# Kernel optimization log

Measured on AMD Instinct MI355X. Metric: run time of the kernel, lower is better.

## Reference

```python
"""Hybrid bidirectional encoder trunk: DEPTH interleaved layers (GLA linear attention / dilated sliding-window attention),
macaron SwiGLU pair, memory cross-attention, T5 relative bias, RMSNorm pre-norm. Applied with the same weights to two
request groups.
Inputs: x_prompt (BATCH, SEQ, D_MODEL), x_sample (DEC_BATCH, DEC_SEQ, D_MODEL), mem_prompt (BATCH, 256, D_MODEL),
mem_sample (DEC_BATCH, 256, D_MODEL), then weights.
Outputs: (y_prompt (BATCH, SEQ, D_MODEL), y_sample (DEC_BATCH, DEC_SEQ, D_MODEL)).
"""
import jax, jax.numpy as jnp
from jax import lax
import numpy as np

D_MODEL = 1024
BATCH = 2
SEQ = 8192
DEPTH = 2
DEC_BATCH = 1
DEC_SEQ = 16384

MEM_LEN = 256
D_FF = 2816
EPS = 1e-6
N_MIXERS = 2
GLA_HEADS = 4
GLA_DK = D_MODEL // 2 // GLA_HEADS
GLA_DV = D_MODEL // GLA_HEADS
GLA_RANK = 16
GLA_TAU = 16.0
GLA_CHUNK = 64
GLA_IN = 2 * GLA_HEADS * GLA_DK + 2 * GLA_HEADS * GLA_DV + 2 * GLA_RANK
DIL_GROUPS = ((128, 1), (512, 4), (2048, 16))
N_DIL = len(DIL_GROUPS)
DIL_HEADS = 16
DIL_HD = D_MODEL // DIL_HEADS
DIL_QKV = 3 * N_DIL * DIL_HEADS * DIL_HD
NUM_BUCKETS = 32
MAX_DISTANCE = 1024
X_HEADS = 4
X_HD = D_MODEL // X_HEADS
N_A = (DEPTH + 1) // 2
N_B = DEPTH // 2
NEG = -1e30


def rmsnorm(x, g):
    xf = x.astype(jnp.float32)
    y = xf * lax.rsqrt(jnp.mean(xf * xf, axis=-1, keepdims=True) + EPS)
    return (y * g.astype(jnp.float32)).astype(x.dtype)


def swiglu(x, w_in, w_out):
    a, b = jnp.split(x @ w_in, 2, axis=-1)
    return (jax.nn.silu(a) * b) @ w_out


def t5_bucket(rel):
    half = NUM_BUCKETS // 2
    max_exact = half // 2
    ret = (rel > 0).astype(np.int32) * half
    n = np.abs(rel)
    large = max_exact + (np.log(np.maximum(n, 1) / max_exact) / np.log(MAX_DISTANCE / max_exact) * (half - max_exact)).astype(np.int32)
    large = np.minimum(large, half - 1)
    return (ret + np.where(n < max_exact, n, large)).astype(np.int32)


def gla_scan(q, k, v, g):
    B, H, S, DK = q.shape
    DV = v.shape[-1]
    n = S // GLA_CHUNK
    causal = np.tril(np.ones((GLA_CHUNK, GLA_CHUNK), dtype=bool))

    def chunks(t):
        return jnp.moveaxis(t.reshape(B, H, n, GLA_CHUNK, t.shape[-1]), 2, 0)

    def step(state, inp):
        qc, kc, vc, gc = inp
        b = jnp.cumsum(gc, axis=2)
        inter = jnp.einsum('bhck,bhkv->bhcv', qc * jnp.exp(b), state)
        diff = b[:, :, :, None, :] - b[:, :, None, :, :]
        decay = jnp.exp(jnp.where(causal[:, :, None], diff, -jnp.inf))
        att = jnp.einsum('bhijk,bhjk->bhij', qc[:, :, :, None, :] * decay, kc)
        intra = jnp.einsum('bhij,bhjv->bhiv', att, vc)
        b_last = b[:, :, -1:, :]
        new_state = jnp.exp(b_last[:, :, 0, :])[..., None] * state + jnp.einsum('bhck,bhcv->bhkv', kc * jnp.exp(b_last - b), vc)
        return new_state, inter + intra

    state0 = jnp.zeros((B, H, DK, DV), jnp.float32)
    _, out = lax.scan(step, state0, (chunks(q), chunks(k), chunks(v), chunks(g)))
    return jnp.moveaxis(out, 0, 2).reshape(B, H, S, DV)


def gla_mixer(h, w_in, wg_f, bg_f, wg_b, bg_b, g_norm, w_out):
    B, S, _ = h.shape
    dq = GLA_HEADS * GLA_DK
    dv = GLA_HEADS * GLA_DV
    proj = h @ w_in
    q, k, v, r, zf, zb = jnp.split(proj, [dq, 2 * dq, 2 * dq + dv, 2 * dq + 2 * dv, 2 * dq + 2 * dv + GLA_RANK], axis=-1)

    def heads(t, d):
        return t.reshape(B, S, GLA_HEADS, d).transpose(0, 2, 1, 3).astype(jnp.float32)

    def log_gate(z, wg, bg):
        return heads(jax.nn.log_sigmoid((z @ wg + bg).astype(jnp.float32)) / GLA_TAU, GLA_DK)

    q = heads(q, GLA_DK) * (GLA_DK ** -0.5)
    k = heads(k, GLA_DK)
    v = heads(v, GLA_DV)
    gf = log_gate(zf, wg_f, bg_f)
    gb = log_gate(zb, wg_b, bg_b)
    flip = lambda t: jnp.flip(t, axis=2)
    o = gla_scan(q, k, v, gf) + flip(gla_scan(flip(q), flip(k), flip(v), flip(gb)))
    o = o.transpose(0, 2, 1, 3)
    o = o * lax.rsqrt(jnp.mean(o * o, axis=-1, keepdims=True) + EPS) * g_norm.reshape(GLA_HEADS, GLA_DV).astype(jnp.float32)
    o = o.reshape(B, S, dv).astype(h.dtype) * jax.nn.silu(r)
    return o @ w_out


def dilated_group(q, k, v, r, n_side, bias_cols):
    B, S, H, D = q.shape
    L = S // r
    W = n_side
    nb = -(-L // W)
    Lp = nb * W
    N = B * r

    def sub(t):
        return t.reshape(B, L, r, H, D).transpose(0, 2, 1, 3, 4).reshape(N, L, H, D)

    qs, ks, vs = sub(q), sub(k), sub(v)
    qb = jnp.pad(qs, ((0, 0), (0, Lp - L), (0, 0), (0, 0))).reshape(N, nb, W, H, D)

    def band(t):
        tp = jnp.pad(t, ((0, 0), (W, Lp - L + W), (0, 0), (0, 0))).reshape(N, nb + 2, W, H, D)
        return jnp.concatenate([tp[:, :-2], tp[:, 1:-1], tp[:, 2:]], axis=2)

    kb, vb = band(ks), band(vs)
    rel = np.arange(3 * W)[None, :] - W - np.arange(W)[:, None]
    key_pos = np.arange(nb)[:, None] * W - W + np.arange(3 * W)[None, :]
    mask = (np.abs(rel) <= W)[None] & ((key_pos >= 0) & (key_pos < L))[:, None, :]
    bias = jnp.transpose(bias_cols[t5_bucket(rel * r)], (2, 0, 1)).astype(jnp.float32)
    s = jnp.einsum('nbqhd,nbkhd->nbhqk', qb, kb).astype(jnp.float32) * (D ** -0.5) + bias
    s = jnp.where(mask[None, :, None], s, NEG)
    mx = jnp.max(s, axis=-1, keepdims=True)
    p = jnp.exp(s - mx)
    l = jnp.sum(p, axis=-1, keepdims=True)
    o = jnp.einsum('nbhqk,nbkhd->nbqhd', p, vb.astype(jnp.float32))
    o = o / jnp.moveaxis(l[..., 0], 2, 3)[..., None]
    lse = jnp.moveaxis((mx + jnp.log(l))[..., 0], 2, 3)

    def unsub(t):
        rest = t.shape[3:]
        t = t.reshape((N, Lp) + rest)[:, :L]
        return jnp.swapaxes(t.reshape((B, r, L) + rest), 1, 2).reshape((B, S) + rest)

    return unsub(o), unsub(lse)


def dilated_mixer(h, w_qkv, w_out, rel_bias):
    B, S, _ = h.shape
    qkv = (h @ w_qkv).reshape(B, S, 3, N_DIL, DIL_HEADS, DIL_HD)
    outs, lses = [], []
    for g, (window, r) in enumerate(DIL_GROUPS):
        o, lse = dilated_group(qkv[:, :, 0, g], qkv[:, :, 1, g], qkv[:, :, 2, g], r, window // (2 * r),
                               rel_bias[:, g * DIL_HEADS:(g + 1) * DIL_HEADS])
        outs.append(o)
        lses.append(lse)
    wts = jax.nn.softmax(jnp.stack(lses), axis=0)
    o = jnp.sum(wts[..., None] * jnp.stack(outs), axis=0)
    return o.reshape(B, S, D_MODEL).astype(h.dtype) @ w_out


def cross_attn(h, m, w_q, w_kv, w_o):
    B, S, _ = h.shape
    M = m.shape[1]
    q = (h @ w_q).reshape(B, S, X_HEADS, X_HD)
    kv = (m @ w_kv).reshape(B, M, 2, X_HEADS, X_HD)
    s = jnp.einsum('bqhd,bkhd->bhqk', q, kv[:, :, 0]).astype(jnp.float32) * (X_HD ** -0.5)
    p = jax.nn.softmax(s, axis=-1)
    o = jnp.einsum('bhqk,bkhd->bqhd', p, kv[:, :, 1].astype(jnp.float32))
    return o.reshape(B, S, D_MODEL).astype(h.dtype) @ w_o


def trunk(x, mem, rel_bias, norm_ffn1, ffn1_in, ffn1_out, norm_mix, gla_w_in, gla_wg_f, gla_bg_f, gla_wg_b, gla_bg_b,
          gla_norm, gla_w_out, dil_w_qkv, dil_w_out, norm_cross, norm_mem, cross_w_q, cross_w_kv, cross_w_o,
          norm_ffn2, ffn2_in, ffn2_out, norm_final):
    for i in range(DEPTH):
        x = x + 0.5 * swiglu(rmsnorm(x, norm_ffn1[i]), ffn1_in[i], ffn1_out[i])
        h = rmsnorm(x, norm_mix[i])
        j = i // N_MIXERS
        if i % N_MIXERS == 0:
            x = x + gla_mixer(h, gla_w_in[j], gla_wg_f[j], gla_bg_f[j], gla_wg_b[j], gla_bg_b[j], gla_norm[j], gla_w_out[j])
        else:
            x = x + dilated_mixer(h, dil_w_qkv[j], dil_w_out[j], rel_bias)
        x = x + cross_attn(rmsnorm(x, norm_cross[i]), rmsnorm(mem, norm_mem[i]), cross_w_q[i], cross_w_kv[i], cross_w_o[i])
        x = x + 0.5 * swiglu(rmsnorm(x, norm_ffn2[i]), ffn2_in[i], ffn2_out[i])
    return rmsnorm(x, norm_final)


def setup_inputs(seed: int = 0) -> dict:
    key = jax.random.key(seed)
    ks = jax.random.split(key, 32)
    f32 = jnp.float32

    def w(k, shape, fan_in):
        return jax.random.normal(k, shape, f32) * (fan_in ** -0.5)

    def gain(k, shape):
        return 1.0 + 0.05 * jax.random.normal(k, shape, f32)

    D = D_MODEL
    return {
        'x_prompt': jax.random.normal(ks[0], (BATCH, SEQ, D), f32),
        'x_sample': jax.random.normal(ks[1], (DEC_BATCH, DEC_SEQ, D), f32),
        'mem_prompt': jax.random.normal(ks[2], (BATCH, MEM_LEN, D), f32),
        'mem_sample': jax.random.normal(ks[3], (DEC_BATCH, MEM_LEN, D), f32),
        'rel_bias': 0.1 * jax.random.normal(ks[4], (NUM_BUCKETS, N_DIL * DIL_HEADS), f32),
        'norm_ffn1': gain(ks[5], (DEPTH, D)),
        'ffn1_in': w(ks[6], (DEPTH, D, 2 * D_FF), D),
        'ffn1_out': w(ks[7], (DEPTH, D_FF, D), D_FF),
        'norm_mix': gain(ks[8], (DEPTH, D)),
        'gla_w_in': w(ks[9], (N_A, D, GLA_IN), D),
        'gla_wg_f': w(ks[10], (N_A, GLA_RANK, GLA_HEADS * GLA_DK), GLA_RANK),
        'gla_bg_f': 0.1 * jax.random.normal(ks[11], (N_A, GLA_HEADS * GLA_DK), f32),
        'gla_wg_b': w(ks[12], (N_A, GLA_RANK, GLA_HEADS * GLA_DK), GLA_RANK),
        'gla_bg_b': 0.1 * jax.random.normal(ks[13], (N_A, GLA_HEADS * GLA_DK), f32),
        'gla_norm': gain(ks[14], (N_A, GLA_HEADS * GLA_DV)),
        'gla_w_out': w(ks[15], (N_A, GLA_HEADS * GLA_DV, D), GLA_HEADS * GLA_DV),
        'dil_w_qkv': w(ks[16], (N_B, D, DIL_QKV), D),
        'dil_w_out': w(ks[17], (N_B, DIL_HEADS * DIL_HD, D), DIL_HEADS * DIL_HD),
        'norm_cross': gain(ks[18], (DEPTH, D)),
        'norm_mem': gain(ks[19], (DEPTH, D)),
        'cross_w_q': w(ks[20], (DEPTH, D, D), D),
        'cross_w_kv': w(ks[21], (DEPTH, D, 2 * D), D),
        'cross_w_o': w(ks[22], (DEPTH, D, D), D),
        'norm_ffn2': gain(ks[23], (DEPTH, D)),
        'ffn2_in': w(ks[24], (DEPTH, D, 2 * D_FF), D),
        'ffn2_out': w(ks[25], (DEPTH, D_FF, D), D_FF),
        'norm_final': gain(ks[26], (D,)),
    }


def reference(x_prompt, x_sample, mem_prompt, mem_sample, rel_bias, norm_ffn1, ffn1_in, ffn1_out, norm_mix,
              gla_w_in, gla_wg_f, gla_bg_f, gla_wg_b, gla_bg_b, gla_norm, gla_w_out, dil_w_qkv, dil_w_out,
              norm_cross, norm_mem, cross_w_q, cross_w_kv, cross_w_o, norm_ffn2, ffn2_in, ffn2_out, norm_final):
    y_prompt = trunk(x_prompt, mem_prompt, rel_bias, norm_ffn1, ffn1_in, ffn1_out, norm_mix, gla_w_in, gla_wg_f,
                     gla_bg_f, gla_wg_b, gla_bg_b, gla_norm, gla_w_out, dil_w_qkv, dil_w_out, norm_cross, norm_mem,
                     cross_w_q, cross_w_kv, cross_w_o, norm_ffn2, ffn2_in, ffn2_out, norm_final)
    y_sample = trunk(x_sample, mem_sample, rel_bias, norm_ffn1, ffn1_in, ffn1_out, norm_mix, gla_w_in, gla_wg_f,
                     gla_bg_f, gla_wg_b, gla_bg_b, gla_norm, gla_w_out, dil_w_qkv, dil_w_out, norm_cross, norm_mem,
                     cross_w_q, cross_w_kv, cross_w_o, norm_ffn2, ffn2_in, ffn2_out, norm_final)
    return (y_prompt, y_sample)
```

## Files before the change

kernel.hip:

```cpp
#include <hip/hip_runtime.h>
#include <hip/hip_cooperative_groups.h>
#include <cstdio>
#include <cstdint>
namespace cg = cooperative_groups;

#define LAS __attribute__((address_space(3)))
typedef unsigned short bf16_t;
typedef short bf16x8 __attribute__((ext_vector_type(8)));
typedef short bf16x4 __attribute__((ext_vector_type(4)));
typedef float f32x4 __attribute__((ext_vector_type(4)));
typedef float f32x2 __attribute__((ext_vector_type(2)));
typedef unsigned u32x4 __attribute__((ext_vector_type(4)));
typedef unsigned u32x2 __attribute__((ext_vector_type(2)));

#ifndef OPMASK
#define OPMASK 0xFFFFFFFFu
#endif
#define EN(o) ((OPMASK >> (o)) & 1u)
#ifndef PROBE_REP
#define PROBE_REP 0u
#endif
#ifndef PROBE_SYNC
#define PROBE_SYNC 0
#endif
constexpr int T = 32768, DM = 1024, DFF = 2816;
constexpr float EPS = 1e-6f;
constexpr int BM = 256, BK = 64, HALF = 128, HTB = HALF * BK * 2, STAGE_BYTES = 8 * HTB, NXCD = 8, WGM = 8;
constexpr int LDS_X = STAGE_BYTES;
constexpr int LDS_BYTES = 160 * 1024;
constexpr int LDS_CTL = LDS_BYTES - 64;

constexpr size_t E_FFN1_IN = 0, E_FFN1_OUT = 5767168, E_FFN2_IN = 8650752, E_FFN2_OUT = 14417920, E_CQ = 17301504, E_CKV = 18350080,
                 E_CO = 20447232, E_MIX_IN = 21495808, E_MIX_OUT = 30932992, E_GT = 31981568, E_HM = 35127296, E_WEND = 38273024;
constexpr size_t OFF_XB = E_WEND * 2, OFF_PART = OFF_XB + (size_t)T * DM * 2, OFF_BTAB = OFF_PART + (size_t)T * 16, OFF_STAGE = OFF_BTAB + 32768;
constexpr size_t ST_HID = 0, ST_MEMN = 184549376, ST_KV = 186122240;
constexpr size_t ST_ABUF = 0, ST_QK = 67108864, ST_GG = 83886080, ST_VV = 117440512, ST_OF = 134217728, ST_OB = 167772160, ST_SLOC = 201326592, ST_DVEC = 209715200;
constexpr size_t ST_QKG = 67108864, ST_VTG = 167772160;
constexpr size_t OFF_CTL = OFF_STAGE + 218103808;
constexpr size_t CTL_BYTES = 16384;
constexpr size_t WS_NEED = OFF_CTL + CTL_BYTES;

struct Params {
    const float* in[27];
    float* X;
    unsigned char* ws;
    int ph_lo, ph_hi;
};

__device__ __forceinline__ unsigned cvt_pk_bf16(float lo, float hi) { unsigned r; asm volatile("v_cvt_pk_bf16_f32 %0, %1, %2" : "=v"(r) : "v"(lo), "v"(hi)); return r; }
__device__ __forceinline__ float bf2f(bf16_t b) { return __uint_as_float(((unsigned)b) << 16); }
__device__ __forceinline__ bf16_t f2bf(float f) { return (bf16_t)(cvt_pk_bf16(f, 0.f) & 0xffffu); }

__host__ __device__ __forceinline__ int lds_byte(int r, int c) { const int st = (r >> 4) * 2 + (c >> 5), rr = r & 15, cc = c & 31, ob = rr * 64 + cc * 2; return st * 1024 + (ob ^ (((ob >> 9) & 1) << 5)); }
__host__ __device__ __forceinline__ void stage_rc(int b, int& R, int& C) { const int st = b / 1024, sb = b % 1024, swz = sb ^ (((sb >> 9) & 1) << 5); R = (st >> 1) * 16 + swz / 64; C = (st & 1) * 32 + (swz % 64) / 2; }
__host__ __device__ __forceinline__ int perm32(int rho) { const int n = rho >> 4, i = rho & 15; return 8 * (i >> 2) + 4 * n + (i & 3); }

struct Unit { int pm, pn, b; const char* a; const char* bt; };

__device__ __forceinline__ int dil_token0(int n0, int r) {
    const int sb = n0 < 8192 ? 0 : (n0 < 16384 ? 8192 : 16384), S = n0 < 16384 ? 8192 : 16384, L = S / r;
    const int c = (n0 - sb) / L, l0 = (n0 - sb) % L;
    return sb + l0 * r + c;
}

struct Sched {
    const char* A; const char* Bt;
    int a_tile, b_tile, a_batch, b_batch, seqB;
    int nM, nN, nB, G, c, mode, r;
    __device__ __forceinline__ bool next(int i, Unit& u) const {
        const int per = nM * nN; const long tot = (long)per * nB;
        const long L = (long)i * G + c; if (L >= tot) return false;
        int b = (int)(L / per); int wgid = (int)(L % per);
        { const int q = per / NXCD, rr = per % NXCD, xcd = wgid % NXCD, off = wgid / NXCD; wgid = (xcd < rr ? xcd * (q + 1) : rr * (q + 1) + (xcd - rr) * q) + off; }
        const int nig = WGM * nN, gid = wgid / nig, fm = gid * WGM, gsz = (nM - fm) < WGM ? (nM - fm) : WGM;
        u.pm = fm + ((wgid % nig) % gsz); u.pn = (wgid % nig) / gsz; u.b = b;
        const char* a = A + (long)b * a_batch; const char* bt = Bt + (long)b * b_batch;
        if (mode == 2) a += (long)dil_token0(u.pm * 256, r) * (DM * 2); else a += (long)u.pm * a_tile;
        if (mode == 3) bt += (long)dil_token0(u.pn * 256, r) * (DM * 2); else bt += (long)u.pn * b_tile;
        if (mode == 1) { const int s = u.pm < 32 ? 0 : (u.pm < 64 ? 1 : 2); bt += (long)s * seqB; }
        u.a = a; u.bt = bt; return true;
    }
};


typedef unsigned long long u64_t;
__device__ __forceinline__ float ldsys_f(const float* p) { return __hip_atomic_load(p, __ATOMIC_RELAXED, __HIP_MEMORY_SCOPE_SYSTEM); }
__device__ __forceinline__ bf16_t ldsys_h(const bf16_t* p) { return __hip_atomic_load(p, __ATOMIC_RELAXED, __HIP_MEMORY_SCOPE_SYSTEM); }
__device__ __forceinline__ u32x2 ld_sys8(const void* p) {
    const u64_t a = __hip_atomic_load((const u64_t*)p, __ATOMIC_RELAXED, __HIP_MEMORY_SCOPE_SYSTEM); return (u32x2){(unsigned)a, (unsigned)(a >> 32)};
}
__device__ __forceinline__ u32x4 ld_sys16u(const void* p) {
    const u64_t* q = (const u64_t*)p;
    const u64_t a = __hip_atomic_load(q, __ATOMIC_RELAXED, __HIP_MEMORY_SCOPE_SYSTEM), b = __hip_atomic_load(q + 1, __ATOMIC_RELAXED, __HIP_MEMORY_SCOPE_SYSTEM);
    return (u32x4){(unsigned)a, (unsigned)(a >> 32), (unsigned)b, (unsigned)(b >> 32)};
}
__device__ __forceinline__ bf16x8 ld_sys16(const void* p) { return __builtin_bit_cast(bf16x8, ld_sys16u(p)); }
__device__ __forceinline__ f32x4 ld_sys16f(const void* p) { return __builtin_bit_cast(f32x4, ld_sys16u(p)); }

__device__ __forceinline__ float rstd_of(const float* part, int row) {
    const f32x4 p = ld_sys16f(part + (size_t)row * 4);
    return rsqrtf(((p[0] + p[1]) + (p[2] + p[3])) * (1.0f / 1024.0f) + EPS);
}


__device__ __forceinline__ void rstd8(const float* part, int row0, float (&rs)[8]) {
    f32x4 pp[8];
#pragma unroll
    for (int i = 0; i < 8; ++i) pp[i] = ld_sys16f(part + (size_t)(row0 + (i >> 2) * 128 + (i & 3) * 16) * 4);
#pragma unroll
    for (int i = 0; i < 8; ++i) rs[i] = rsqrtf(((pp[i][0] + pp[i][1]) + (pp[i][2] + pp[i][3])) * (1.0f / 1024.0f) + EPS);
}

#define LBAR() do { asm volatile("s_waitcnt lgkmcnt(0)" ::: "memory"); __builtin_amdgcn_s_barrier(); asm volatile("" ::: "memory"); } while (0)

struct EpiPlain {
    bf16_t* O; int ldc; int bstride;
    __device__ __forceinline__ void operator()(const f32x4 (&acc)[2][2][4][2], const Unit& u, int wr, int wc, int fr, int fq) const {
        bf16_t* base = O + (long)u.b * bstride;
#pragma unroll
        for (int ai = 0; ai < 2; ++ai)
#pragma unroll
            for (int m = 0; m < 4; ++m) { const int row = u.pm * 256 + ai * 128 + wr * 64 + m * 16 + fr;
#pragma unroll
                for (int bj = 0; bj < 2; ++bj) { const int col = u.pn * 256 + bj * 128 + wc * 32 + 8 * fq;
                    const f32x4 v0 = acc[ai][bj][m][0], v1 = acc[ai][bj][m][1];
                    u32x4 w; w.x = cvt_pk_bf16(v0[0], v0[1]); w.y = cvt_pk_bf16(v0[2], v0[3]); w.z = cvt_pk_bf16(v1[0], v1[1]); w.w = cvt_pk_bf16(v1[2], v1[3]);
                    *(u32x4*)(base + (long)row * ldc + col) = w; } }
    }
};
struct EpiSwiGLU {
    bf16_t* H; const float* part;
    __device__ __forceinline__ void operator()(const f32x4 (&acc)[2][2][4][2], const Unit& u, int wr, int wc, int fr, int fq) const {
        float rs8[8]; rstd8(part, u.pm * 256 + wr * 64 + fr, rs8);
#pragma unroll
        for (int ai = 0; ai < 2; ++ai)
#pragma unroll
            for (int m = 0; m < 4; ++m) { const int row = u.pm * 256 + ai * 128 + wr * 64 + m * 16 + fr; const float rs = rs8[ai * 4 + m];
                float h[8];
#pragma unroll
                for (int n = 0; n < 2; ++n)
#pragma unroll
                    for (int j = 0; j < 4; ++j) { const float a = acc[ai][0][m][n][j] * rs, b = acc[ai][1][m][n][j] * rs; h[n * 4 + j] = a * b / (1.0f + __expf(-a)); }
                u32x4 w; w.x = cvt_pk_bf16(h[0], h[1]); w.y = cvt_pk_bf16(h[2], h[3]); w.z = cvt_pk_bf16(h[4], h[5]); w.w = cvt_pk_bf16(h[6], h[7]);
                *(u32x4*)(H + (long)row * DFF + u.pn * 128 + wc * 32 + 8 * fq) = w; }
    }
};
struct EpiResid {
    float* X; bf16_t* XB; float* part; float scale; LAS float* xt;
    __device__ __forceinline__ void operator()(const f32x4 (&acc)[2][2][4][2], const Unit& u, int wr, int wc, int fr, int fq) const {
#pragma unroll
        for (int ai = 0; ai < 2; ++ai)
#pragma unroll
            for (int m = 0; m < 4; ++m) { const int rl = ai * 128 + wr * 64 + m * 16 + fr; const long row = (long)u.pm * 256 + rl; float ss = 0.f;
#pragma unroll
                for (int bj = 0; bj < 2; ++bj) { const int col = u.pn * 256 + bj * 128 + wc * 32 + 8 * fq;
                    float* xp = X + row * DM + col;
                    f32x4 x0 = *(const f32x4*)xp, x1 = *(const f32x4*)(xp + 4);
                    x0 += acc[ai][bj][m][0] * scale; x1 += acc[ai][bj][m][1] * scale;
                    *(f32x4*)xp = x0; *(f32x4*)(xp + 4) = x1;
                    u32x4 w; w.x = cvt_pk_bf16(x0[0], x0[1]); w.y = cvt_pk_bf16(x0[2], x0[3]); w.z = cvt_pk_bf16(x1[0], x1[1]); w.w = cvt_pk_bf16(x1[2], x1[3]);
                    *(u32x4*)(XB + row * DM + col) = w;
                    ss += (x0[0] * x0[0] + x0[1] * x0[1]) + (x0[2] * x0[2] + x0[3] * x0[3]) + (x1[0] * x1[0] + x1[1] * x1[1]) + (x1[2] * x1[2] + x1[3] * x1[3]); }
                ss += __shfl_xor(ss, 16); ss += __shfl_xor(ss, 32);
                if (fq == 0) xt[rl * 4 + wc] = ss;
                asm volatile("" ::: "memory"); }
        LBAR();
        const int lane = fq * 16 + fr;
        if (lane < 32) { const int q = wc * 32 + lane, rl = (q >> 6) * 128 + wr * 64 + (q & 63);
            const f32x4 s = *(const LAS f32x4*)(xt + rl * 4);
            part[((size_t)u.pm * 256 + rl) * 4 + u.pn] = (s[0] + s[1]) + (s[2] + s[3]); }
    }
};
struct EpiGlaProj {
    bf16_t* QK; float* GG; bf16_t* VV; bf16_t* AB; const float* part; const float* bgf; const float* bgb; int h;
    __device__ __forceinline__ void operator()(const f32x4 (&acc)[2][2][4][2], const Unit& u, int wr, int wc, int fr, int fq) const {
        float rs8[8]; rstd8(part, u.pm * 256 + wr * 64 + fr, rs8);
#pragma unroll
        for (int ai = 0; ai < 2; ++ai)
#pragma unroll
            for (int m = 0; m < 4; ++m) { const long row = (long)u.pm * 256 + ai * 128 + wr * 64 + m * 16 + fr; const float rs = rs8[ai * 4 + m];
#pragma unroll
                for (int bj = 0; bj < 2; ++bj) { const int col = bj * 128 + wc * 32 + 8 * fq;
                    f32x4 v0 = acc[ai][bj][m][0] * rs, v1 = acc[ai][bj][m][1] * rs;
                    if (u.pn == 1) {
                        const float* bp = (bj == 0 ? bgf : bgb) + h * 128 + wc * 32 + 8 * fq;
                        const f32x4 b0 = *(const f32x4*)bp, b1 = *(const f32x4*)(bp + 4);
#pragma unroll
                        for (int j = 0; j < 4; ++j) { float z = v0[j] + b0[j]; v0[j] = (fminf(z, 0.f) - log1pf(__expf(-fabsf(z)))) * (1.0f / 16.0f);
                                                      z = v1[j] + b1[j]; v1[j] = (fminf(z, 0.f) - log1pf(__expf(-fabsf(z)))) * (1.0f / 16.0f); }
                        float* gp = GG + row * 256 + col; *(f32x4*)gp = v0; *(f32x4*)(gp + 4) = v1;
                    } else {
                        if (u.pn == 3) {
#pragma unroll
                            for (int j = 0; j < 4; ++j) { v0[j] = v0[j] / (1.0f + __expf(-v0[j])); v1[j] = v1[j] / (1.0f + __expf(-v1[j])); } }
                        u32x4 w; w.x = cvt_pk_bf16(v0[0], v0[1]); w.y = cvt_pk_bf16(v0[2], v0[3]); w.z = cvt_pk_bf16(v1[0], v1[1]); w.w = cvt_pk_bf16(v1[2], v1[3]);
                        bf16_t* dst = u.pn == 0 ? QK + row * 256 + col : (u.pn == 2 ? VV + row * 256 + col : AB + row * DM + h * 256 + col);
                        *(u32x4*)dst = w; } } }
    }
};
struct EpiDilQK {
    bf16_t* O; const float* part; int r;
    __device__ __forceinline__ void operator()(const f32x4 (&acc)[2][2][4][2], const Unit& u, int wr, int wc, int fr, int fq) const {
        const int tok0 = dil_token0(u.pm * 256, r);
        float rs8[8];
        { f32x4 pp[8];
#pragma unroll
          for (int i = 0; i < 8; ++i) pp[i] = ld_sys16f(part + (size_t)(tok0 + ((i >> 2) * 128 + wr * 64 + (i & 3) * 16 + fr) * r) * 4);
#pragma unroll
          for (int i = 0; i < 8; ++i) rs8[i] = rsqrtf(((pp[i][0] + pp[i][1]) + (pp[i][2] + pp[i][3])) * (1.0f / 1024.0f) + EPS); }
#pragma unroll
        for (int ai = 0; ai < 2; ++ai)
#pragma unroll
            for (int m = 0; m < 4; ++m) { const int rl = ai * 128 + wr * 64 + m * 16 + fr; const long row = (long)u.pm * 256 + rl; const float rs = rs8[ai * 4 + m];
#pragma unroll
                for (int bj = 0; bj < 2; ++bj) { const int col = u.pn * 256 + bj * 128 + wc * 32 + 8 * fq;
                    const f32x4 v0 = acc[ai][bj][m][0] * rs, v1 = acc[ai][bj][m][1] * rs;
                    u32x4 w; w.x = cvt_pk_bf16(v0[0], v0[1]); w.y = cvt_pk_bf16(v0[2], v0[3]); w.z = cvt_pk_bf16(v1[0], v1[1]); w.w = cvt_pk_bf16(v1[2], v1[3]);
                    *(u32x4*)(O + row * 512 + col) = w; }
                asm volatile("" ::: "memory"); }
    }
};
struct EpiDilVT {
    bf16_t* O; const float* part; int r;
    __device__ __forceinline__ void operator()(const f32x4 (&acc)[2][2][4][2], const Unit& u, int wr, int wc, int fr, int fq) const {
        const int tok0 = dil_token0(u.pn * 256, r);
#pragma unroll
        for (int bj = 0; bj < 2; ++bj) { const int cl = bj * 128 + wc * 32 + 8 * fq; float rs[8];
#pragma unroll
            for (int j = 0; j < 8; ++j) rs[j] = rstd_of(part, tok0 + (cl + j) * r);
#pragma unroll
            for (int ai = 0; ai < 2; ++ai)
#pragma unroll
                for (int m = 0; m < 4; ++m) { const int row = ai * 128 + wr * 64 + m * 16 + fr;
                    const f32x4 v0 = acc[ai][bj][m][0], v1 = acc[ai][bj][m][1];
                    u32x4 w; w.x = cvt_pk_bf16(v0[0] * rs[0], v0[1] * rs[1]); w.y = cvt_pk_bf16(v0[2] * rs[2], v0[3] * rs[3]);
                    w.z = cvt_pk_bf16(v1[0] * rs[4], v1[1] * rs[5]); w.w = cvt_pk_bf16(v1[2] * rs[6], v1[3] * rs[7]);
                    *(u32x4*)(O + (long)row * T + u.pn * 256 + cl) = w;
                    asm volatile("" ::: "memory"); } }
    }
};
struct EpiScores {
    bf16_t* P; const float* part; LAS f32x2* xt;
    __device__ __forceinline__ void operator()(const f32x4 (&acc)[2][2][4][2], const Unit& u, int wr, int wc, int fr, int fq) const {
        float rs8[8]; rstd8(part, u.pm * 256 + wr * 64 + fr, rs8);
#pragma unroll
        for (int ai = 0; ai < 2; ++ai)
#pragma unroll
            for (int m = 0; m < 4; ++m) { const int rl = ai * 128 + wr * 64 + m * 16 + fr; const float r_ = rs8[ai * 4 + m];
                float mx = -3.0e38f;
#pragma unroll
                for (int bj = 0; bj < 2; ++bj)
#pragma unroll
                    for (int n = 0; n < 2; ++n)
#pragma unroll
                        for (int j = 0; j < 4; ++j) mx = fmaxf(mx, acc[ai][bj][m][n][j] * r_);
                mx = fmaxf(mx, __shfl_xor(mx, 16)); mx = fmaxf(mx, __shfl_xor(mx, 32));
                float l = 0.f;
#pragma unroll
                for (int bj = 0; bj < 2; ++bj)
#pragma unroll
                    for (int n = 0; n < 2; ++n)
#pragma unroll
                        for (int j = 0; j < 4; ++j) l += __expf(acc[ai][bj][m][n][j] * r_ - mx);
                l += __shfl_xor(l, 16); l += __shfl_xor(l, 32);
                if (fq == 0) xt[rl * 4 + wc] = (f32x2){mx, l};
                asm volatile("" ::: "memory"); }
        LBAR();
#pragma unroll
        for (int ai = 0; ai < 2; ++ai)
#pragma unroll
            for (int m = 0; m < 4; ++m) { const int rl = ai * 128 + wr * 64 + m * 16 + fr; const long row = (long)u.pm * 256 + rl; const float r_ = rs8[ai * 4 + m];
                const f32x2 a = xt[rl * 4 + 0], b = xt[rl * 4 + 1], c = xt[rl * 4 + 2], d = xt[rl * 4 + 3];
                const float M = fmaxf(fmaxf(a.x, b.x), fmaxf(c.x, d.x));
                const float Ls = a.y * __expf(a.x - M) + b.y * __expf(b.x - M) + c.y * __expf(c.x - M) + d.y * __expf(d.x - M);
                const float inv = 1.0f / Ls;
#pragma unroll
                for (int bj = 0; bj < 2; ++bj) { const int col = u.pn * 256 + bj * 128 + wc * 32 + 8 * fq; float p[8];
#pragma unroll
                    for (int n = 0; n < 2; ++n)
#pragma unroll
                        for (int j = 0; j < 4; ++j) p[n * 4 + j] = __expf(acc[ai][bj][m][n][j] * r_ - M) * inv;
                    u32x4 w; w.x = cvt_pk_bf16(p[0], p[1]); w.y = cvt_pk_bf16(p[2], p[3]); w.z = cvt_pk_bf16(p[4], p[5]); w.w = cvt_pk_bf16(p[6], p[7]);
                    *(u32x4*)(P + row * DM + col) = w; }
                asm volatile("" ::: "memory"); }
    }
};


struct EpiAny {
    int kind;
// ... 166 lines not shown
    const int i2 = tid & 31;
#pragma unroll
    for (int t = 0; t < NT; ++t) if (t < nvalid) {
#pragma unroll
        for (int jj = 0; jj < 4; ++jj) { const int j = (tid >> 5) + 16 * jj; const float a = tile[t * 4160 + (2 * i2) * 65 + j], b = tile[t * 4160 + (2 * i2 + 1) * 65 + j];
            *(unsigned*)(dst + (size_t)(dr0[t] + j) * ld_dst + k0[t] + 2 * i2) = cvt_pk_bf16(a, b); }
    }
    __syncthreads();
}
__device__ __forceinline__ int map_row(int kind, int n0, float& scale) {
    scale = 1.0f;
    if (EN(23) && kind == 1) { if (n0 < DFF) return (n0 / 128) * 256 + (n0 % 128); const int j = n0 - DFF; return (j / 128) * 256 + 128 + (j % 128); }
    if (EN(24) && kind == 2) {
        if (n0 < 512) { scale = 0.08838834764831845f; return (n0 / 128) * 1024 + (n0 % 128); }
        if (n0 < 1024) { const int j = n0 - 512; return (j / 128) * 1024 + 128 + (j % 128); }
        if (n0 < 2048) { const int j = n0 - 1024; return (j / 256) * 1024 + 512 + (j % 256); }
        const int j = n0 - 2048; return (j / 256) * 1024 + 768 + (j % 256);
    }
    if (EN(25) && kind == 3) { const int tg = n0 / 1024, h = (n0 % 1024) / 64, t = tg / 3, g = tg % 3, hc = h >> 2, hl = h & 3;
        if (t == 0) scale = 0.125f;
        if (t < 2) return hc * 2304 + g * 512 + t * 256 + hl * 64;
        return hc * 2304 + 1536 + g * 256 + hl * 64; }
    return n0;
}
__device__ __forceinline__ void conv_weight(const float* src, int K, int N, int ld_src, bf16_t* dst, const float* gain, int kind, LAS float* tile, int& rot) {
    constexpr int NT = 4;
    const int nk = K / 64, nn = N / 64, tot = nk * nn, G = gridDim.x;
    for (int t0 = (int)((blockIdx.x + G - (rot % G)) % G); t0 < tot; t0 += G * NT) {
        int k0[NT], n0[NT], dr0[NT]; float sc[NT]; int nvalid = 0;
#pragma unroll
        for (int j = 0; j < NT; ++j) { const int t = t0 + j * G; const bool ok = t < tot; const int tt = ok ? t : t0; const int kt = tt % nk, ntile = tt / nk;
            k0[j] = kt * 64; n0[j] = ntile * 64; dr0[j] = map_row(kind, ntile * 64, sc[j]); nvalid += ok ? 1 : 0; }
        conv_tiles<NT>(src, ld_src, k0, n0, dst, K, dr0, gain, sc, nvalid, tile);
    }
    rot += tot;
}
__device__ __forceinline__ const float* x_in_row(const Params& p, int t) { return t < 16384 ? p.in[0] + (size_t)t * DM : p.in[1] + (size_t)(t - 16384) * DM; }

__device__ __forceinline__ void phase_prologue(const Params& p, int layer, LAS unsigned char* lds) {
    unsigned char* ws = p.ws; bf16_t* WB = (bf16_t*)ws; LAS float* tile = (LAS float*)lds;
    int tid = threadIdx.x; asm volatile("" : "+v"(tid)); const int lane = tid & 63, wid = tid >> 6, nwv = gridDim.x * 8, gw = blockIdx.x * 8 + wid;
    int rot = 0;
    conv_weight(p.in[6] + (size_t)layer * DM * 2 * DFF, DM, 2 * DFF, 2 * DFF, WB + E_FFN1_IN, p.in[5] + layer * DM, 1, tile, rot);
    conv_weight(p.in[7] + (size_t)layer * DFF * DM, DFF, DM, DM, WB + E_FFN1_OUT, nullptr, 0, tile, rot);
    conv_weight(p.in[24] + (size_t)layer * DM * 2 * DFF, DM, 2 * DFF, 2 * DFF, WB + E_FFN2_IN, p.in[23] + layer * DM, 1, tile, rot);
    conv_weight(p.in[25] + (size_t)layer * DFF * DM, DFF, DM, DM, WB + E_FFN2_OUT, nullptr, 0, tile, rot);
    conv_weight(p.in[21] + (size_t)layer * DM * 2048, DM, 2048, 2048, WB + E_CKV, nullptr, 0, tile, rot);
    conv_weight(p.in[22] + (size_t)layer * DM * DM, DM, DM, DM, WB + E_CO, nullptr, 0, tile, rot);
    if (layer == 0) {
        conv_weight(p.in[9], DM, 3072, 3104, WB + E_MIX_IN, p.in[8], 2, tile, rot);
        conv_weight(p.in[15], DM, DM, DM, WB + E_MIX_OUT, nullptr, 0, tile, rot);
        for (size_t idx = (size_t)blockIdx.x * 512 + tid; idx < (size_t)2 * 512 * 1024; idx += (size_t)gridDim.x * 512) {
            const int c = (int)(idx & 1023), n = (int)((idx >> 10) & 511), dir = (int)(idx >> 19);
            const float* wi = p.in[9] + (size_t)c * 3104 + 3072 + dir * 16; const float* wg = (dir ? p.in[12] : p.in[10]) + n;
            float s = 0.f;
#pragma unroll
            for (int r = 0; r < 16; ++r) s += wi[r] * wg[r * 512];
            s *= p.in[8][c];
            WB[E_MIX_IN + (size_t)((n >> 7) * 1024 + 256 + dir * 128 + (n & 127)) * DM + c] = f2bf(s);
        }
    } else {
        conv_weight(p.in[16], DM, 9216, 9216, WB + E_MIX_IN, p.in[8] + DM, 3, tile, rot);
        conv_weight(p.in[17], DM, DM, DM, WB + E_MIX_OUT, nullptr, 0, tile, rot);
    }
    { const float* src = p.in[20] + (size_t)layer * DM * DM; const float* g = p.in[18] + layer * DM;
      for (size_t idx = ((size_t)blockIdx.x * 512 + tid) * 4; idx < (size_t)DM * DM; idx += (size_t)gridDim.x * 512 * 4) {
          const f32x4 v = *(const f32x4*)(src + idx); const float s = g[idx >> 10] * 0.0625f;
          u32x2 w; w.x = cvt_pk_bf16(v[0] * s, v[1] * s); w.y = cvt_pk_bf16(v[2] * s, v[3] * s);
          *(u32x2*)(WB + E_CQ + idx) = w; } }
    { bf16_t* MEMN = (bf16_t*)(ws + OFF_STAGE + ST_MEMN); const float* g = p.in[19] + layer * DM;
      for (int row = gw; row < 768; row += nwv) {
          const float* src = row < 512 ? p.in[2] + (size_t)row * DM : p.in[3] + (size_t)(row - 512) * DM;
          f32x4 v[4]; float ss = 0.f;
#pragma unroll
          for (int i = 0; i < 4; ++i) { v[i] = *(const f32x4*)(src + i * 256 + lane * 4); ss += (v[i][0] * v[i][0] + v[i][1] * v[i][1]) + (v[i][2] * v[i][2] + v[i][3] * v[i][3]); }
#pragma unroll
          for (int o = 1; o < 64; o <<= 1) ss += __shfl_xor(ss, o);
          const float rs = rsqrtf(ss * (1.0f / 1024.0f) + EPS);
#pragma unroll
          for (int i = 0; i < 4; ++i) { const f32x4 gg = *(const f32x4*)(g + i * 256 + lane * 4);
              u32x2 w; w.x = cvt_pk_bf16(v[i][0] * rs * gg[0], v[i][1] * rs * gg[1]); w.y = cvt_pk_bf16(v[i][2] * rs * gg[2], v[i][3] * rs * gg[3]);
              *(u32x2*)(MEMN + (size_t)row * DM + i * 256 + lane * 4) = w; } } }
    if (layer == 0) {
        bf16_t* XB = (bf16_t*)(ws + OFF_XB); float* part = (float*)(ws + OFF_PART);
        for (int row = gw; row < T; row += nwv) {
            const float* src = x_in_row(p, row); f32x4 v[4]; float ss = 0.f;
#pragma unroll
            for (int i = 0; i < 4; ++i) { v[i] = *(const f32x4*)(src + i * 256 + lane * 4); ss += (v[i][0] * v[i][0] + v[i][1] * v[i][1]) + (v[i][2] * v[i][2] + v[i][3] * v[i][3]); }
#pragma unroll
            for (int o = 1; o < 64; o <<= 1) ss += __shfl_xor(ss, o);
#pragma unroll
            for (int i = 0; i < 4; ++i) { *(f32x4*)(p.X + (size_t)row * DM + i * 256 + lane * 4) = v[i];
                u32x2 w; w.x = cvt_pk_bf16(v[i][0], v[i][1]); w.y = cvt_pk_bf16(v[i][2], v[i][3]);
                *(u32x2*)(XB + (size_t)row * DM + i * 256 + lane * 4) = w; }
            if (lane == 0) *(f32x4*)(part + (size_t)row * 4) = (f32x4){ss, 0.f, 0.f, 0.f};
        }
        float* bt = (float*)(ws + OFF_BTAB);
        for (int idx = blockIdx.x * 512 + tid; idx < 3 * 16 * 129; idx += gridDim.x * 512) {
            const int rel = idx % 129 - 64, h = (idx / 129) % 16, g = idx / (129 * 16); const int r = g == 0 ? 1 : (g == 1 ? 4 : 16);
            const int rr = rel * r, n = rr < 0 ? -rr : rr; int bk;
            if (n < 8) bk = n; else bk = 8 + (n >= 15) + (n >= 27) + (n >= 50) + (n >= 91) + (n >= 166) + (n >= 305) + (n >= 559);
            if (rr > 0) bk += 16;
            bt[idx] = p.in[4][bk * 48 + g * 16 + h];
        }
    }
}

__device__ __forceinline__ void phase_final(const Params& p) {
    const float* part = (const float*)(p.ws + OFF_PART); const float* g = p.in[26];
    int tid = threadIdx.x; asm volatile("" : "+v"(tid)); const int lane = tid & 63, wid = tid >> 6, nwv = gridDim.x * 8, gw = blockIdx.x * 8 + wid;
    for (int row = gw; row < T; row += nwv) { const float rs = rstd_of(part, row);
#pragma unroll
        for (int i = 0; i < 4; ++i) { float* xp = p.X + (size_t)row * DM + i * 256 + lane * 4; const f32x4 v = ld_sys16f(xp); const f32x4 gg = *(const f32x4*)(g + i * 256 + lane * 4);
            *(f32x4*)xp = (f32x4){v[0] * rs * gg[0], v[1] * rs * gg[1], v[2] * rs * gg[2], v[3] * rs * gg[3]}; } }
}

__device__ __forceinline__ void gla_combine(const Params& p, int h) {
    unsigned char* st = p.ws + OFF_STAGE; const float* OF = (const float*)(st + ST_OF); const float* OB = (const float*)(st + ST_OB); bf16_t* AB = (bf16_t*)(st + ST_ABUF);
    const float* gn = p.in[14] + h * 256;
    int tid = threadIdx.x; asm volatile("" : "+v"(tid)); const int lane = tid & 63, wid = tid >> 6, nwv = gridDim.x * 8, gw = blockIdx.x * 8 + wid;
    const f32x4 gg = *(const f32x4*)(gn + lane * 4);
    for (int row = gw; row < T; row += nwv) {
        const f32x4 a = ld_sys16f(OF + (size_t)row * 256 + lane * 4), b = ld_sys16f(OB + (size_t)row * 256 + lane * 4);
        const f32x4 o = a + b; float ss = (o[0] * o[0] + o[1] * o[1]) + (o[2] * o[2] + o[3] * o[3]);
#pragma unroll
        for (int s = 1; s < 64; s <<= 1) ss += __shfl_xor(ss, s);
        const float rs = rsqrtf(ss * (1.0f / 256.0f) + EPS);
        bf16_t* ap = AB + (size_t)row * DM + h * 256 + lane * 4; const u32x2 rr = ld_sys8(ap);
        const float r0 = __uint_as_float(rr.x << 16), r1 = __uint_as_float(rr.x & 0xffff0000u), r2 = __uint_as_float(rr.y << 16), r3 = __uint_as_float(rr.y & 0xffff0000u);
        u32x2 w; w.x = cvt_pk_bf16(o[0] * rs * gg[0] * r0, o[1] * rs * gg[1] * r1); w.y = cvt_pk_bf16(o[2] * rs * gg[2] * r2, o[3] * rs * gg[3] * r3);
        *(u32x2*)ap = w;
    }
}

constexpr int SC_QP = 0, SC_KP = 17408, SC_KT = 34816, SC_VT = 53248, SC_ATT = 62464, SC_SS = 71680, SC_QS = 89088, SC_BL = 91136;

template <bool OUT>
__device__ __forceinline__ void gla_scan(const Params& p, LAS unsigned char* lds) {
    unsigned char* st = p.ws + OFF_STAGE;
    const bf16_t* QK = (const bf16_t*)(st + ST_QK); const float* GG = (const float*)(st + ST_GG); const bf16_t* VV = (const bf16_t*)(st + ST_VV);
    float* SLOC = (float*)(st + ST_SLOC); float* DVEC = (float*)(st + ST_DVEC);
    int tid = threadIdx.x; asm volatile("" : "+v"(tid)); const int lane = tid & 63, w = tid >> 6, l15 = lane & 15, quad = lane >> 4;
    LAS bf16_t* QP = (LAS bf16_t*)(lds + SC_QP); LAS bf16_t* KP = (LAS bf16_t*)(lds + SC_KP); LAS bf16_t* KT = (LAS bf16_t*)(lds + SC_KT);
    LAS bf16_t* VT = (LAS bf16_t*)(lds + SC_VT); LAS bf16_t* ATT = (LAS bf16_t*)(lds + SC_ATT); LAS bf16_t* SS = (LAS bf16_t*)(lds + SC_SS);
    LAS float* QS = (LAS float*)(lds + SC_QS); LAS float* BL = (LAS float*)(lds + SC_BL);
    for (int unit = blockIdx.x; unit < 256; unit += gridDim.x) {
        const int slice = unit & 3, dir = (unit >> 2) & 1, seg = unit >> 3;
        const int sfirst = seg < 8 ? 0 : (seg < 16 ? 8 : 16), nseg = seg < 16 ? 8 : 16;
        const int sigma = dir == 0 ? seg - sfirst : sfirst + nseg - 1 - seg;
        float* oout = (float*)(st + (dir == 0 ? ST_OF : ST_OB));
        f32x4 S[4];
#pragma unroll
        for (int d = 0; d < 4; ++d) S[d] = (f32x4){0.f, 0.f, 0.f, 0.f};
        if (OUT) {
            for (int sp = 0; sp < sigma; ++sp) {
                const int sg = dir == 0 ? sfirst + sp : sfirst + nseg - 1 - sp;
                const float* sl = SLOC + (size_t)(sg * 2 + dir) * 128 * 256; const float* dv = DVEC + (size_t)(sg * 2 + dir) * 128;
#pragma unroll
                for (int r = 0; r < 4; ++r) { const int dk = 16 * w + 4 * quad + r; const float dd = ldsys_f(dv + dk);
#pragma unroll
                    for (int d = 0; d < 4; ++d) S[d][r] = S[d][r] * dd + ldsys_f(sl + (size_t)dk * 256 + slice * 64 + d * 16 + l15); }
            }
        }
        float dsum = 0.f;
        const int dkc = tid & 127, qr = tid >> 7;
        const int dvc = tid & 63, jr = tid >> 6;
        for (int ch = 0; ch < 16; ++ch) {
            const int tb = seg * 1024 + (dir == 0 ? ch * 64 : (15 - ch) * 64);
            float g[16]; float q[16], k[16];
#pragma unroll
            for (int ii = 0; ii < 16; ++ii) { const int ip = qr * 16 + ii; const int tok = tb + (dir == 0 ? ip : 63 - ip);
                g[ii] = ldsys_f(GG + (size_t)tok * 256 + dir * 128 + dkc);
                if (OUT) q[ii] = bf2f(ldsys_h(QK + (size_t)tok * 256 + dkc));
                k[ii] = bf2f(ldsys_h(QK + (size_t)tok * 256 + 128 + dkc)); }
            unsigned vpk[4];
            { float v[8];
#pragma unroll
              for (int jj = 0; jj < 8; ++jj) { const int jp = jr * 8 + jj; const int tok = tb + (dir == 0 ? jp : 63 - jp); v[jj] = bf2f(ldsys_h(VV + (size_t)tok * 256 + slice * 64 + dvc)); }
#pragma unroll
              for (int jj = 0; jj < 4; ++jj) vpk[jj] = cvt_pk_bf16(v[2 * jj], v[2 * jj + 1]); }
#pragma unroll
            for (int ii = 1; ii < 16; ++ii) g[ii] += g[ii - 1];
            QS[qr * 128 + dkc] = g[15];
            *(LAS u32x4*)(VT + dvc * 72 + jr * 8) = (u32x4){vpk[0], vpk[1], vpk[2], vpk[3]};
            __syncthreads();
            float off = 0.f, tot = 0.f;
#pragma unroll
            for (int qq = 0; qq < 4; ++qq) { const float s = QS[qq * 128 + dkc]; tot += s; if (qq < qr) off += s; }
            if (qr == 0) { BL[dkc] = __expf(tot); dsum += tot; }
            unsigned kt[8];
#pragma unroll
            for (int ii = 0; ii < 16; ii += 2) {
// ... 202 lines not shown
__device__ __forceinline__ unsigned xb_xcc_id() { return (unsigned)__builtin_amdgcn_s_getreg((3 << 11) | 20) & 0xFu; }
#define XB_SPIN(cond, bar) do { unsigned _sp = 0; while (cond) { __builtin_amdgcn_s_sleep(1); \
    if ((++_sp & 255u) == 0u) { if (xb_ld(&(bar)[XB_TMO])) break; if (_sp > XB_SPIN_CAP) { atomicAdd(&(bar)[XB_TMO], 1u); break; } } } } while (0)
struct XcdBarrier { unsigned* bar; unsigned x; volatile LAS unsigned* st; };
__device__ __forceinline__ XcdBarrier xcd_barrier_post(unsigned* bar, volatile LAS unsigned* st) {
    XcdBarrier b; b.bar = bar; b.x = xb_xcc_id(); b.st = st;
    if (threadIdx.x == 0) (void)xb_add(&bar[XB_XCNT(b.x)], 1u);
    return b;
}
__device__ __forceinline__ void xcd_barrier_complete(unsigned* bar, unsigned x, unsigned& nloc, unsigned& nx) {
    const unsigned G = gridDim.x * gridDim.y * gridDim.z;
    unsigned sum, cnt, mine, sp = 0u;
    for (;;) {
        sum = 0u; cnt = 0u; mine = 0u;
#pragma unroll
        for (unsigned j = 0; j < 16; ++j) { const unsigned c = xb_ld(&bar[XB_XCNT(j)]); sum += c; cnt += (c > 0u) ? 1u : 0u; mine = (j == x) ? c : mine; }
        if (sum == G) break;
        __builtin_amdgcn_s_sleep(1);
        if ((++sp & 255u) == 0u) { if (xb_ld(&bar[XB_TMO])) break; if (sp > XB_SPIN_CAP) { atomicAdd(&bar[XB_TMO], 1u); break; } }
    }
    nloc = mine > 0u ? mine : 1u; nx = cnt > 0u ? cnt : 1u;
}
__device__ __forceinline__ void xcd_barrier(const XcdBarrier& b) {
    asm volatile("s_waitcnt vmcnt(0)" ::: "memory");
    __syncthreads();
    if (threadIdx.x == 0) {
        unsigned* bar = b.bar;
        __builtin_amdgcn_s_waitcnt(0);
        unsigned nloc = b.st[0], nx = b.st[1];
        if (nloc == 0u) { xcd_barrier_complete(bar, b.x, nloc, nx); b.st[0] = nloc; b.st[1] = nx; }
        const unsigned old = xb_add(&bar[XB_XSUB(b.x)], 1u);
        const unsigned gen = old / nloc;
        if (old + 1u == (gen + 1u) * nloc) {
            __builtin_amdgcn_fence(__ATOMIC_RELEASE, "agent");
            asm volatile("s_waitcnt vmcnt(0)" ::: "memory");
            const unsigned og = xb_add(&bar[XB_TOP], 1u);
            const unsigned tg = og / nx;
            if (og + 1u == (tg + 1u) * nx) xb_add(&bar[XB_TOPGEN], 1u);
            else XB_SPIN(xb_ld(&bar[XB_TOPGEN]) == tg, bar);
            __builtin_amdgcn_fence(__ATOMIC_ACQUIRE, "agent");
            xb_add(&bar[XB_XGEN(b.x)], 1u);
            asm volatile("s_waitcnt vmcnt(0)" ::: "memory");
        } else {
            XB_SPIN(xb_ld(&bar[XB_XGEN(b.x)]) == gen, bar);
            __builtin_amdgcn_fence(__ATOMIC_ACQUIRE, "agent");
            asm volatile("s_waitcnt vmcnt(0)" ::: "memory");
        }
    }
    __syncthreads();
}

__global__ void __launch_bounds__(512, 2) fwd_megakernel(Params p) {
    extern __shared__ __attribute__((aligned(16))) unsigned char smem[];
    LAS unsigned char* lds = (LAS unsigned char*)smem;
    cg::grid_group grid = cg::this_grid();
    if (threadIdx.x < 2) ((volatile LAS unsigned*)(lds + LDS_CTL))[threadIdx.x] = 0u;
    __syncthreads();
    const XcdBarrier bar = xcd_barrier_post((unsigned*)(p.ws + OFF_CTL), (volatile LAS unsigned*)(lds + LDS_CTL));
    grid.sync();
    unsigned char* ws = p.ws; bf16_t* WB = (bf16_t*)ws; bf16_t* XB = (bf16_t*)(ws + OFF_XB); float* part = (float*)(ws + OFF_PART);
    unsigned char* st = ws + OFF_STAGE;
    for (int ph = p.ph_lo; ph < p.ph_hi; ++ph) {
        if (ph > p.ph_lo) { for (int xs = 0; xs <= PROBE_SYNC; ++xs) xcd_barrier(bar); }
        if (ph == 37) { phase_final(p); continue; }
        const int layer = ph >= 21 ? 1 : 0, q = ph - layer * 21;
        int op = -1, arg = 0;
        if (q == 0) op = 0; else if (q == 1) op = 1; else if (q == 2) op = 2;
        else if (layer == 0) {
            if (q <= 14) { const int hh = (q - 3) / 3, s = (q - 3) % 3; arg = hh; op = 10 + s; }
            else if (q == 15) { op = 13; arg = 3; } else op = q - 16 + 3;
        } else {
            if (q <= 10) { arg = (q - 3) >> 1; op = 20 + ((q - 3) & 1); } else op = q - 11 + 3;
        }
        if (op == 10 && arg > 0) gla_combine(p, arg - 1);
        for (int rep = 0; rep < (((PROBE_REP >> op) & 1u) ? 2 : 1); ++rep) {
        if (op == 0) { if (EN(0)) phase_prologue(p, layer, lds); }
        else if (op == 11) { if (EN(11)) gla_scan<false>(p, lds); }
        else if (op == 12) { if (EN(12)) gla_scan<true>(p, lds); }
        else if (op == 13) { if (EN(13)) gla_combine(p, arg); }
        else if (op == 21) { if (EN(21)) dil_attn(p, arg, lds); }
        else if (EN(1)) {
            GemmJob J;
            for (int j = 0; j < 8; ++j) { if (!get_job(p, op, arg, j, J)) break;
                const float* part = (const float*)(ws + OFF_PART); const int kind = J.e.kind;
                if (EN(22) && kind == 0) { EpiPlain e{(bf16_t*)(ws + J.e.o_off), J.e.ldc, J.e.bstride}; gemm_phase(lds, J.K, J.lda, J.ldb, J.s, e); }
                else if (EN(23) && kind == 1) { EpiSwiGLU e{(bf16_t*)(ws + J.e.o_off), part}; gemm_phase(lds, DM, DM, DM, J.s, e); }
                else if (EN(24) && kind == 2) { EpiResid e{p.X, XB, (float*)(ws + OFF_PART), J.e.scale, (LAS float*)(lds + LDS_X)}; gemm_phase(lds, J.K, J.K, J.K, J.s, e); }
                else if (EN(25) && kind == 3) { EpiGlaProj e{(bf16_t*)(st + ST_QK), (float*)(st + ST_GG), (bf16_t*)(st + ST_VV), (bf16_t*)(st + ST_ABUF), part, p.in[11], p.in[13], J.e.h}; gemm_phase(lds, DM, DM, DM, J.s, e); }
                else if (EN(26) && kind == 4) { EpiDilQK e{(bf16_t*)(ws + J.e.o_off), part, J.e.r}; gemm_phase(lds, DM, J.lda, DM, J.s, e); }
                else if (EN(27) && kind == 5) { EpiDilVT e{(bf16_t*)(ws + J.e.o_off), part, J.e.r}; gemm_phase(lds, DM, DM, J.ldb, J.s, e); }
                else if (EN(28) && kind == 6) { EpiScores e{(bf16_t*)(ws + J.e.o_off), part, (LAS f32x2*)(lds + LDS_X)}; gemm_phase(lds, DM, DM, DM, J.s, e); }
            }
        }
        __syncthreads();
        }
    }
}

extern "C" void kernel_launch(void* const* d_in, const int* in_sizes, int n_in, void* d_out, int out_size, void* d_ws, size_t ws_size, hipStream_t stream) {
    static int grid_blocks = 0;
    if (!grid_blocks) {
        int dev = 0, cus = 0, per_cu = 0;
        hipGetDevice(&dev);
        hipDeviceGetAttribute(&cus, hipDeviceAttributeMultiprocessorCount, dev);
        hipFuncSetAttribute((const void*)fwd_megakernel, hipFuncAttributeMaxDynamicSharedMemorySize, LDS_BYTES);
        hipOccupancyMaxActiveBlocksPerMultiprocessor(&per_cu, fwd_megakernel, 512, LDS_BYTES);
        if (per_cu < 1) per_cu = 1;
        if (per_cu > 1) per_cu = 1;
        grid_blocks = cus * per_cu;
    }
    if (n_in != 27 || ws_size < WS_NEED) { fprintf(stderr, "kernel_launch: unexpected n_in %d / ws_size %zu (need %zu)\n", n_in, ws_size, (size_t)WS_NEED); return; }
    hipMemsetAsync((char*)d_ws + OFF_CTL, 0, CTL_BYTES, stream);
    Params p{};
    for (int i = 0; i < 27; ++i) p.in[i] = (const float*)d_in[i];
    p.X = (float*)d_out; p.ws = (unsigned char*)d_ws; p.ph_lo = 0; p.ph_hi = 38;
    void* args[] = {&p};
    hipError_t e = hipLaunchCooperativeKernel((const void*)fwd_megakernel, dim3(grid_blocks), dim3(512), args, LDS_BYTES, stream);
    if (e != hipSuccess) fprintf(stderr, "cooperative launch failed: %s (grid %d)\n", hipGetErrorString(e), grid_blocks);
}
```

Before: 6.320 ms.

## Version rstd partial buffers per residual and use cached loads

Gives each residual update its own row sum-of-squares partial buffer, indexed by layer and op. Readers can then use ordinary cached vector loads instead of system-scope atomic loads, because a buffer is never overwritten while another phase may still be reading it. The residual epilogue also batches all X loads for a half tile ahead of the update so their memory latency overlaps. The cost is extra workspace (nine partial buffers) and hand-written op-to-buffer index logic, which is fragile and could read stale or wrong partials if a mapping is off.

```diff
diff --git a/kernel.hip b/kernel.hip
--- a/kernel.hip
+++ b/kernel.hip
@@ -38,7 +38,9 @@
 constexpr size_t ST_QKG = 67108864, ST_VTG = 167772160;
 constexpr size_t OFF_CTL = OFF_STAGE + 218103808;
 constexpr size_t CTL_BYTES = 16384;
-constexpr size_t WS_NEED = OFF_CTL + CTL_BYTES;
+constexpr size_t OFF_PARTV = OFF_CTL + CTL_BYTES;
+constexpr size_t PARTV_BYTES = (size_t)T * 16;
+constexpr size_t WS_NEED = OFF_PARTV + 9 * PARTV_BYTES;
 
 struct Params {
     const float* in[27];
@@ -98,7 +100,7 @@
 __device__ __forceinline__ f32x4 ld_sys16f(const void* p) { return __builtin_bit_cast(f32x4, ld_sys16u(p)); }
 
 __device__ __forceinline__ float rstd_of(const float* part, int row) {
-    const f32x4 p = ld_sys16f(part + (size_t)row * 4);
+    const f32x4 p = *(const f32x4*)(part + (size_t)row * 4);
     return rsqrtf(((p[0] + p[1]) + (p[2] + p[3])) * (1.0f / 1024.0f) + EPS);
 }
 
@@ -106,7 +108,7 @@
 __device__ __forceinline__ void rstd8(const float* part, int row0, float (&rs)[8]) {
     f32x4 pp[8];
 #pragma unroll
-    for (int i = 0; i < 8; ++i) pp[i] = ld_sys16f(part + (size_t)(row0 + (i >> 2) * 128 + (i & 3) * 16) * 4);
+    for (int i = 0; i < 8; ++i) pp[i] = *(const f32x4*)(part + (size_t)(row0 + (i >> 2) * 128 + (i & 3) * 16) * 4);
 #pragma unroll
     for (int i = 0; i < 8; ++i) rs[i] = rsqrtf(((pp[i][0] + pp[i][1]) + (pp[i][2] + pp[i][3])) * (1.0f / 1024.0f) + EPS);
 }
@@ -149,21 +151,27 @@
     float* X; bf16_t* XB; float* part; float scale; LAS float* xt;
     __device__ __forceinline__ void operator()(const f32x4 (&acc)[2][2][4][2], const Unit& u, int wr, int wc, int fr, int fq) const {
 #pragma unroll
-        for (int ai = 0; ai < 2; ++ai)
+        for (int ai = 0; ai < 2; ++ai) {
+            f32x4 xv[4][2][2];
+#pragma unroll
+            for (int m = 0; m < 4; ++m)
+#pragma unroll
+                for (int bj = 0; bj < 2; ++bj) { const float* xp = X + ((long)u.pm * 256 + ai * 128 + wr * 64 + m * 16 + fr) * DM + u.pn * 256 + bj * 128 + wc * 32 + 8 * fq;
+                    xv[m][bj][0] = *(const f32x4*)xp; xv[m][bj][1] = *(const f32x4*)(xp + 4); }
 #pragma unroll
             for (int m = 0; m < 4; ++m) { const int rl = ai * 128 + wr * 64 + m * 16 + fr; const long row = (long)u.pm * 256 + rl; float ss = 0.f;
 #pragma unroll
                 for (int bj = 0; bj < 2; ++bj) { const int col = u.pn * 256 + bj * 128 + wc * 32 + 8 * fq;
                     float* xp = X + row * DM + col;
-                    f32x4 x0 = *(const f32x4*)xp, x1 = *(const f32x4*)(xp + 4);
-                    x0 += acc[ai][bj][m][0] * scale; x1 += acc[ai][bj][m][1] * scale;
+                    const f32x4 x0 = xv[m][bj][0] + acc[ai][bj][m][0] * scale, x1 = xv[m][bj][1] + acc[ai][bj][m][1] * scale;
                     *(f32x4*)xp = x0; *(f32x4*)(xp + 4) = x1;
                     u32x4 w; w.x = cvt_pk_bf16(x0[0], x0[1]); w.y = cvt_pk_bf16(x0[2], x0[3]); w.z = cvt_pk_bf16(x1[0], x1[1]); w.w = cvt_pk_bf16(x1[2], x1[3]);
                     *(u32x4*)(XB + row * DM + col) = w;
                     ss += (x0[0] * x0[0] + x0[1] * x0[1]) + (x0[2] * x0[2] + x0[3] * x0[3]) + (x1[0] * x1[0] + x1[1] * x1[1]) + (x1[2] * x1[2] + x1[3] * x1[3]); }
                 ss += __shfl_xor(ss, 16); ss += __shfl_xor(ss, 32);
-                if (fq == 0) xt[rl * 4 + wc] = ss;
-                asm volatile("" ::: "memory"); }
+                if (fq == 0) xt[rl * 4 + wc] = ss; }
+            asm volatile("" ::: "memory");
+        }
         LBAR();
         const int lane = fq * 16 + fr;
         if (lane < 32) { const int q = wc * 32 + lane, rl = (q >> 6) * 128 + wr * 64 + (q & 63);
@@ -205,7 +213,7 @@
         float rs8[8];
         { f32x4 pp[8];
 #pragma unroll
-          for (int i = 0; i < 8; ++i) pp[i] = ld_sys16f(part + (size_t)(tok0 + ((i >> 2) * 128 + wr * 64 + (i & 3) * 16 + fr) * r) * 4);
+          for (int i = 0; i < 8; ++i) pp[i] = *(const f32x4*)(part + (size_t)(tok0 + ((i >> 2) * 128 + wr * 64 + (i & 3) * 16 + fr) * r) * 4);
 #pragma unroll
           for (int i = 0; i < 8; ++i) rs8[i] = rsqrtf(((pp[i][0] + pp[i][1]) + (pp[i][2] + pp[i][3])) * (1.0f / 1024.0f) + EPS); }
 #pragma unroll
@@ -538,7 +546,7 @@
               u32x2 w; w.x = cvt_pk_bf16(v[i][0] * rs * gg[0], v[i][1] * rs * gg[1]); w.y = cvt_pk_bf16(v[i][2] * rs * gg[2], v[i][3] * rs * gg[3]);
               *(u32x2*)(MEMN + (size_t)row * DM + i * 256 + lane * 4) = w; } } }
     if (layer == 0) {
-        bf16_t* XB = (bf16_t*)(ws + OFF_XB); float* part = (float*)(ws + OFF_PART);
+        bf16_t* XB = (bf16_t*)(ws + OFF_XB); float* part = (float*)(ws + OFF_PARTV);
         for (int row = gw; row < T; row += nwv) {
             const float* src = x_in_row(p, row); f32x4 v[4]; float ss = 0.f;
 #pragma unroll
@@ -563,7 +571,7 @@
 }
 
 __device__ __forceinline__ void phase_final(const Params& p) {
-    const float* part = (const float*)(p.ws + OFF_PART); const float* g = p.in[26];
+    const float* part = (const float*)(p.ws + OFF_PARTV + 8 * PARTV_BYTES); const float* g = p.in[26];
     int tid = threadIdx.x; asm volatile("" : "+v"(tid)); const int lane = tid & 63, wid = tid >> 6, nwv = gridDim.x * 8, gw = blockIdx.x * 8 + wid;
     for (int row = gw; row < T; row += nwv) { const float rs = rstd_of(part, row);
 #pragma unroll
@@ -932,10 +940,12 @@
         else if (EN(1)) {
             GemmJob J;
             for (int j = 0; j < 8; ++j) { if (!get_job(p, op, arg, j, J)) break;
-                const float* part = (const float*)(ws + OFF_PART); const int kind = J.e.kind;
+                const int nres = layer * 4 + (op >= 7 ? 3 : (op >= 5 && op < 10 ? 2 : (op == 4 || op == 3 ? 1 : (op == 2 ? 0 : (op == 1 ? 0 : (op == 6 ? 3 : 1))))));
+                const int vr = (op == 1) ? layer * 4 : ((op == 10 || op == 20) ? layer * 4 + 1 : (op == 4 ? layer * 4 + 2 : layer * 4 + 3));
+                const float* part = (const float*)(ws + OFF_PARTV + (size_t)vr * PARTV_BYTES); float* partw = (float*)(ws + OFF_PARTV + (size_t)(nres + 1) * PARTV_BYTES); const int kind = J.e.kind;
                 if (EN(22) && kind == 0) { EpiPlain e{(bf16_t*)(ws + J.e.o_off), J.e.ldc, J.e.bstride}; gemm_phase(lds, J.K, J.lda, J.ldb, J.s, e); }
                 else if (EN(23) && kind == 1) { EpiSwiGLU e{(bf16_t*)(ws + J.e.o_off), part}; gemm_phase(lds, DM, DM, DM, J.s, e); }
-                else if (EN(24) && kind == 2) { EpiResid e{p.X, XB, (float*)(ws + OFF_PART), J.e.scale, (LAS float*)(lds + LDS_X)}; gemm_phase(lds, J.K, J.K, J.K, J.s, e); }
+                else if (EN(24) && kind == 2) { EpiResid e{p.X, XB, partw, J.e.scale, (LAS float*)(lds + LDS_X)}; gemm_phase(lds, J.K, J.K, J.K, J.s, e); }
                 else if (EN(25) && kind == 3) { EpiGlaProj e{(bf16_t*)(st + ST_QK), (float*)(st + ST_GG), (bf16_t*)(st + ST_VV), (bf16_t*)(st + ST_ABUF), part, p.in[11], p.in[13], J.e.h}; gemm_phase(lds, DM, DM, DM, J.s, e); }
                 else if (EN(26) && kind == 4) { EpiDilQK e{(bf16_t*)(ws + J.e.o_off), part, J.e.r}; gemm_phase(lds, DM, J.lda, DM, J.s, e); }
                 else if (EN(27) && kind == 5) { EpiDilVT e{(bf16_t*)(ws + J.e.o_off), part, J.e.r}; gemm_phase(lds, DM, DM, J.ldb, J.s, e); }
```

Result: faster. 6.186 ms (-2.1%).
